# Kernel optimization log

Hardware: AMD Instinct MI355X
Metric: run time of the kernel (lower is better)

The kernel has to match this reference:

```python
"""Hybrid bidirectional backbone layer for a diffusion / flow-matching generator over latent tokens.

Each layer: adaLN-modulated RMSNorm -> ONE combined input projection whose columns are partitioned
among two parallel token mixers (HGRN2 gated linear recurrence with state expansion, scanned in
raster order; GLA gated linear attention with a low-rank data-dependent decay, scanned in
column-major order), both bidirectional and chunkwise, each widened Mamba-style with a SiLU gate
path; each branch is projected to D_MODEL, merged by per-channel sigmoid gates from the input,
then one output projection and a gated residual add. Context tokens form an un-noised prefix of
the same trunk: they are modulated by c_ctx, read only context, and every latent scan starts from
its direction's final context state. A final RMSNorm closes the trunk.

Inputs: x (BATCH, SEQ, D_MODEL), c (BATCH, D_MODEL), ctx (BATCH, CTX_LEN, D_MODEL), c_ctx (D_MODEL,)
plus per-layer parameters. Output: (BATCH, SEQ, D_MODEL) latent stream.
"""
import jax, jax.numpy as jnp
from jax import lax
import numpy as np

D_MODEL = 2048
BATCH = 2
SEQ = 8192
DEPTH = 1

GRID_W = 64
CTX_LEN = 256
CHUNK = 64
EPS = 1e-6
A_HEADS = 16
A_DK = 128
A_DV = 128
A_KW = A_HEADS * A_DK
A_VW = A_HEADS * A_DV
B_HEADS = 4
B_DK = 256
B_DV = 512
B_KW = B_HEADS * B_DK
B_VW = B_HEADS * B_DV
B_RANK = 16
GATE_NORMALIZER = 16.0
IN_COLS = (A_KW, A_VW, A_KW, A_KW, A_VW, B_KW, B_KW, B_VW, B_RANK, B_RANK, B_VW, D_MODEL, D_MODEL)
N_IN = sum(IN_COLS)


def rms_norm(x, g):
    xf = x.astype(jnp.float32)
    y = xf * lax.rsqrt(jnp.mean(xf * xf, axis=-1, keepdims=True) + EPS)
    return (y * g.astype(jnp.float32)).astype(x.dtype)


def heads(t, n_heads):
    b, l, w = t.shape
    return t.reshape(b, l, n_heads, w // n_heads).transpose(0, 2, 1, 3)


def unheads(t):
    b, h, l, d = t.shape
    return t.transpose(0, 2, 1, 3).reshape(b, l, h * d)


def to_colmajor(t):
    b, l, w = t.shape
    rows = l // GRID_W
    return t.reshape(b, rows, GRID_W, w).transpose(0, 2, 1, 3).reshape(b, l, w)


def from_colmajor(t):
    b, l, w = t.shape
    rows = l // GRID_W
    return t.reshape(b, GRID_W, rows, w).transpose(0, 2, 1, 3).reshape(b, l, w)


def identity(t):
    return t


def chunked_gated_scan(q, k, v, log_f, s0):
    """S_t = diag(exp(log_f_t)) S_{t-1} + k_t v_t^T ; o_t = S_t^T q_t, chunkwise over CHUNK tokens.
    q, k, log_f: (B, H, L, dk); v: (B, H, L, dv); s0: (B, H, dk, dv). Returns o (B, H, L, dv), S_L."""
    out_dtype = v.dtype
    b, h, l, dk = q.shape
    dv = v.shape[-1]
    n = l // CHUNK

    def chunks(t):
        return jnp.moveaxis(t.astype(jnp.float32).reshape(b, h, n, CHUNK, t.shape[-1]), 2, 0)

    incl = jnp.tril(jnp.ones((CHUNK, CHUNK), dtype=bool))[:, :, None]

    def step(state, inp):
        qc, kc, vc, lfc = inp
        cum = jnp.cumsum(lfc, axis=-2)
        o_inter = jnp.einsum('bhcd,bhde->bhce', qc * jnp.exp(cum), state)
        rel = cum[:, :, :, None, :] - cum[:, :, None, :, :]
        decay = jnp.exp(jnp.where(incl, rel, -jnp.inf))
        scores = jnp.einsum('bhid,bhjd,bhijd->bhij', qc, kc, decay)
        o_intra = jnp.einsum('bhij,bhje->bhie', scores, vc)
        last = cum[:, :, -1:, :]
        k_to_end = kc * jnp.exp(last - cum)
        new_state = jnp.exp(last[:, :, 0, :])[..., None] * state + jnp.einsum('bhcd,bhce->bhde', k_to_end, vc)
        return new_state, o_inter + o_intra

    s_final, o = lax.scan(step, s0.astype(jnp.float32), (chunks(q), chunks(k), chunks(v), chunks(log_f)))
    o = jnp.moveaxis(o, 0, 2).reshape(b, h, l, dv)
    return o.astype(out_dtype), s_final


def bidirectional_scan(q, k_fwd, k_bwd, v, lf_fwd, lf_bwd, s0_fwd, s0_bwd):
    o_f, s_f = chunked_gated_scan(q, k_fwd, v, lf_fwd, s0_fwd)
    o_b, s_b = chunked_gated_scan(jnp.flip(q, 2), jnp.flip(k_bwd, 2), jnp.flip(v, 2), jnp.flip(lf_bwd, 2), s0_bwd)
    return o_f + jnp.flip(o_b, 2), s_f, s_b


def group_rms_gate(o, n_heads, g, gate):
    b, l, w = o.shape
    of = o.astype(jnp.float32).reshape(b, l, n_heads, w // n_heads)
    of = of * lax.rsqrt(jnp.mean(of * of, axis=-1, keepdims=True) + EPS)
    return (of.reshape(b, l, w) * g.astype(jnp.float32)).astype(gate.dtype) * jax.nn.silu(gate)


def hybrid_mixer(h, w_in, lb, gk_w, gk_b, a_norm_g, b_norm_g, w_pa, w_pb, w_out, states, latent, with_output):
    split_at = [int(s) for s in np.cumsum(IN_COLS)[:-1]]
    (a_q, a_i, a_ff, a_fb, a_g, b_q, b_k, b_v, b_rf, b_rb, b_g, m_a, m_b) = jnp.split(
        jnp.einsum('bld,dn->bln', h, w_in), split_at, axis=-1)
    s_af0, s_ab0, s_bf0, s_bb0 = states

    lb = lb.astype(jnp.float32)
    f_f = lb[:A_KW] + (1.0 - lb[:A_KW]) * jax.nn.sigmoid(a_ff.astype(jnp.float32))
    f_b = lb[A_KW:] + (1.0 - lb[A_KW:]) * jax.nn.sigmoid(a_fb.astype(jnp.float32))
    o_a, s_af, s_ab = bidirectional_scan(
        heads(a_q, A_HEADS), heads(1.0 - f_f, A_HEADS), heads(1.0 - f_b, A_HEADS), heads(a_i, A_HEADS),
        heads(jnp.log(f_f), A_HEADS), heads(jnp.log(f_b), A_HEADS), s_af0, s_ab0)

    order, unorder = (to_colmajor, from_colmajor) if latent else (identity, identity)
    lf_bf = jax.nn.log_sigmoid(jnp.einsum('blr,rk->blk', b_rf, gk_w[0]).astype(jnp.float32)
                               + gk_b[0].astype(jnp.float32)) / GATE_NORMALIZER
    lf_bb = jax.nn.log_sigmoid(jnp.einsum('blr,rk->blk', b_rb, gk_w[1]).astype(jnp.float32)
                               + gk_b[1].astype(jnp.float32)) / GATE_NORMALIZER
    kb = heads(order(b_k), B_HEADS)
    o_b, s_bf, s_bb = bidirectional_scan(
        heads(order(b_q), B_HEADS) * (B_DK ** -0.5), kb, kb, heads(order(b_v), B_HEADS),
        heads(order(lf_bf), B_HEADS), heads(order(lf_bb), B_HEADS), s_bf0, s_bb0)
    new_states = (s_af, s_ab, s_bf, s_bb)
    if not with_output:
        return None, new_states

    o_a = group_rms_gate(unheads(o_a), A_HEADS, a_norm_g, a_g)
    o_b = group_rms_gate(unorder(unheads(o_b)), B_HEADS, b_norm_g, b_g)
    y = (jax.nn.sigmoid(m_a) * jnp.einsum('blv,vd->bld', o_a, w_pa)
         + jax.nn.sigmoid(m_b) * jnp.einsum('blv,vd->bld', o_b, w_pb))
    return jnp.einsum('bld,de->ble', y, w_out), new_states


def setup_inputs(seed: int = 0) -> dict:
    key = jax.random.key(seed)
    ks = jax.random.split(key, 20)
    f32 = jnp.float32
    nrm = lambda k, shape, s: jax.random.normal(k, shape, f32) * s
    return {
        'x': nrm(ks[0], (BATCH, SEQ, D_MODEL), 1.0),
        'c': nrm(ks[1], (BATCH, D_MODEL), 1.0),
        'ctx': nrm(ks[2], (BATCH, CTX_LEN, D_MODEL), 1.0),
        'c_ctx': nrm(ks[3], (D_MODEL,), 1.0),
        'w_ada': nrm(ks[4], (DEPTH, D_MODEL, 3 * D_MODEL), 0.5 * D_MODEL ** -0.5),
        'b_ada': nrm(ks[5], (DEPTH, 3 * D_MODEL), 0.01),
        'norm_g': 1.0 + nrm(ks[6], (DEPTH, D_MODEL), 0.1),
        'w_in': nrm(ks[7], (DEPTH, D_MODEL, N_IN), D_MODEL ** -0.5),
        'hgrn_lb_logits': nrm(ks[8], (DEPTH + 1, 2 * A_KW), 0.5),
        'gla_w_gk': nrm(ks[9], (DEPTH, 2, B_RANK, B_KW), B_RANK ** -0.5),
        'gla_b_gk': nrm(ks[10], (DEPTH, 2, B_KW), 0.1),
        'hgrn_onorm_g': 1.0 + nrm(ks[11], (DEPTH, A_VW), 0.1),
        'gla_onorm_g': 1.0 + nrm(ks[12], (DEPTH, B_VW), 0.1),
        'w_pa': nrm(ks[13], (DEPTH, A_VW, D_MODEL), A_VW ** -0.5),
        'w_pb': nrm(ks[14], (DEPTH, B_VW, D_MODEL), B_VW ** -0.5),
        'w_out': nrm(ks[15], (DEPTH, D_MODEL, D_MODEL), D_MODEL ** -0.5),
        'final_norm_g': 1.0 + nrm(ks[16], (D_MODEL,), 0.1),
    }


def reference(x, c, ctx, c_ctx, w_ada, b_ada, norm_g, w_in, hgrn_lb_logits, gla_w_gk, gla_b_gk,
              hgrn_onorm_g, gla_onorm_g, w_pa, w_pb, w_out, final_norm_g):
    b = x.shape[0]
    lower_bounds = jnp.cumsum(jax.nn.softmax(hgrn_lb_logits.astype(jnp.float32), axis=0), axis=0)
    for l in range(DEPTH):
        shift, scale, gate = jnp.split(jnp.einsum('bd,de->be', jax.nn.silu(c), w_ada[l]) + b_ada[l], 3, axis=-1)
        shift_c, scale_c, gate_c = jnp.split(jnp.einsum('d,de->e', jax.nn.silu(c_ctx), w_ada[l]) + b_ada[l], 3, axis=-1)
        params = (w_in[l], lower_bounds[l], gla_w_gk[l], gla_b_gk[l], hgrn_onorm_g[l], gla_onorm_g[l],
                  w_pa[l], w_pb[l], w_out[l])
        zero_states = (jnp.zeros((b, A_HEADS, A_DK, A_DV), jnp.float32), jnp.zeros((b, A_HEADS, A_DK, A_DV), jnp.float32),
                       jnp.zeros((b, B_HEADS, B_DK, B_DV), jnp.float32), jnp.zeros((b, B_HEADS, B_DK, B_DV), jnp.float32))
        last = l == DEPTH - 1
        h_ctx = rms_norm(ctx, norm_g[l]) * (1.0 + scale_c) + shift_c
        y_ctx, ctx_states = hybrid_mixer(h_ctx, *params, zero_states, latent=False, with_output=not last)
        h_x = rms_norm(x, norm_g[l]) * (1.0 + scale[:, None, :]) + shift[:, None, :]
        y_x, _ = hybrid_mixer(h_x, *params, ctx_states, latent=True, with_output=True)
        x = x + gate[:, None, :] * y_x
        if not last:
            ctx = ctx + gate_c * y_ctx
    return rms_norm(x, final_norm_g)
```

## Files before the change

### kernel.hip

```cpp
#include <hip/hip_runtime.h>
#include <cstdio>
#include <cstdint>

#define LAS __attribute__((address_space(3)))
typedef unsigned short u16;
typedef short bf16x8 __attribute__((ext_vector_type(8)));
typedef float f32x2 __attribute__((ext_vector_type(2)));
typedef float f32x4 __attribute__((ext_vector_type(4)));
typedef float f32x16 __attribute__((ext_vector_type(16)));
typedef unsigned u32x2 __attribute__((ext_vector_type(2)));
typedef unsigned u32x4 __attribute__((ext_vector_type(4)));
typedef __bf16 bf16x2_t __attribute__((ext_vector_type(2)));
typedef _Float16 f16x2_t __attribute__((ext_vector_type(2)));

constexpr int D = 2048, NB = 2, SEQ = 8192, LCTX = 256;
constexpr int M_LAT = NB * SEQ;
constexpr int M_ALL = M_LAT + NB * LCTX;
constexpr int N_IN = 20512;
constexpr int NCHUNK = M_ALL / 32;
constexpr float EPS = 1e-6f;
constexpr int NSCAN_ROWS = 12544;
constexpr int NGATE_ROWS = 8192;

constexpr size_t WS_BAR = 4096;
constexpr size_t WS_FLG = WS_BAR + 16384;
constexpr size_t WS_MOD = WS_FLG + 64 * 256 * 4 * 4;
constexpr size_t WS_SSO = WS_MOD + 3 * 6144 * 4;
constexpr size_t WS_SSA = WS_SSO + (size_t)M_LAT * 32 * 4;
constexpr size_t WS_SSB = WS_SSA + (size_t)M_LAT * 64 * 4;
constexpr size_t WS_WTG = WS_SSB + (size_t)M_LAT * 64 * 4;
constexpr size_t WS_H   = WS_WTG + (size_t)NGATE_ROWS * D * 2;
constexpr size_t WS_WTS = WS_H + (size_t)M_ALL * D * 2;
constexpr size_t WS_LFB = WS_WTS;
constexpr size_t WS_R   = WS_LFB + (size_t)2 * NCHUNK * 1024 * 32 * 2;
constexpr size_t WS_AQ  = WS_R + (size_t)NCHUNK * 32 * 32 * 4;
constexpr size_t WS_AV  = WS_AQ + (size_t)NCHUNK * 2048 * 32 * 2;
constexpr size_t WS_ALF = WS_AV + (size_t)NCHUNK * 2048 * 32 * 2;
constexpr size_t WS_BQ  = WS_ALF + (size_t)2 * NCHUNK * 2048 * 32 * 2;
// ... 216 lines not shown
                                w.x = pk_f16(t[0], t[1]); w.y = pk_f16(t[2], t[3]); w.z = pk_f16(t[4], t[5]); w.w = pk_f16(t[6], t[7]);
                            } else {
                                if (kind == 3) { v0 = v0 * 0.0625f; v1 = v1 * 0.0625f; }
                                w.x = pk_bf16(v0[0], v0[1]); w.y = pk_bf16(v0[2], v0[3]); w.z = pk_bf16(v1[0], v1[1]); w.w = pk_bf16(v1[2], v1[3]);
                            }
                            const int chs = (pn >= 32 && pn < 40) ? ((ch & ~255) | ((ch & 1) << 7) | ((ch & 255) >> 1)) : ch;
                            u16* dst = (u16*)(ws + base) + (((size_t)chunk * 4 + fq) * W + chs) * 8;
                            *(u32x4*)dst = w;
                        }
                    }
            }
    }
};

struct EpiGate {
    unsigned char* ws; u16* OA; u16* OB; const float* gain_a; const float* gain_b; const unsigned* adone;
    __device__ __forceinline__ void operator()(const AccT& acc, const pg8::Unit& u, int wr, int wc, int fr, int fq) const {
        const int pn = u.pn;
        const int row0 = u.pm * 256 + wr * 64 + fr;
        if (pn < 8 || pn >= 24) {
            unsigned spins = 0;
            while (__hip_atomic_load(adone, __ATOMIC_RELAXED, __HIP_MEMORY_SCOPE_AGENT) < 64u) { __builtin_amdgcn_s_sleep(8); if (++spins > (1u << 22)) break; }
            __builtin_amdgcn_fence(__ATOMIC_ACQUIRE, "agent");
        }
        if (pn >= 16) {
            u16* MG = (u16*)(ws + (pn < 24 ? WS_MGA : WS_MGB));
            const int col0 = ((pn - 16) & 7) * 256 + wc * 32 + 8 * fq;
#pragma unroll
            for (int ai = 0; ai < 2; ++ai)
#pragma unroll
                for (int m = 0; m < 4; ++m) { u16* rowp = MG + (size_t)(row0 + ai * 128 + m * 16) * 2048 + col0;
#pragma unroll
                    for (int bj = 0; bj < 2; ++bj) { const f32x4 v0 = acc[ai][bj][m][0], v1 = acc[ai][bj][m][1]; u32x4 w;
                        w.x = pk_bf16(sigmoidf_(v0[0]), sigmoidf_(v0[1])); w.y = pk_bf16(sigmoidf_(v0[2]), sigmoidf_(v0[3]));
                        w.z = pk_bf16(sigmoidf_(v1[0]), sigmoidf_(v1[1])); w.w = pk_bf16(sigmoidf_(v1[2]), sigmoidf_(v1[3]));
                        *(u32x4*)(rowp + bj * 128) = w; } }
        } else {
// ... 28 lines not shown
                        const u32x4 ov = *(const u32x4*)(rowp + bj * 4 * 1024);
                        const f32x4 a0 = acc[ai][bj][m][0], a1 = acc[ai][bj][m][1];
                        float o[8] = {bf_lo(ov.x), bf_hi(ov.x), bf_lo(ov.y), bf_hi(ov.y), bf_lo(ov.z), bf_hi(ov.z), bf_lo(ov.w), bf_hi(ov.w)};
                        float gt[8] = {a0[0], a0[1], a0[2], a0[3], a1[0], a1[1], a1[2], a1[3]};
                        float gg[8] = {g[bj][0][0], g[bj][0][1], g[bj][0][2], g[bj][0][3], g[bj][1][0], g[bj][1][1], g[bj][1][2], g[bj][1][3]};
#pragma unroll
                        for (int e = 0; e < 8; ++e) o[e] = (o[e] * rstd[bj] * gg[e]) * (gt[e] * sigmoidf_(gt[e]));
                        u32x4 w; w.x = pk_bf16(o[0], o[1]); w.y = pk_bf16(o[2], o[3]); w.z = pk_bf16(o[4], o[5]); w.w = pk_bf16(o[6], o[7]);
                        *(u32x4*)(rowp + bj * 4 * 1024) = w;
                    }
                }
        }
    }
};
constexpr int NAG_SCAN = 8;
struct SchedHelp {
    int id; int n_first; const char* A; const char* B;
    __device__ __forceinline__ bool next(int i, pg8::Unit& u) const {
        int pm, tile;
        if (i < n_first) { const int L = i * 128 + id; pm = L & 63; tile = 16 + (L >> 6); }
        else { const int L = (i - n_first) * 192 + id; if (L >= 512 + 64 * NAG_SCAN) return false;
            if (L < 512) { pm = L & 63; tile = 24 + (L >> 6); } else { pm = (L - 512) & 63; tile = (L - 512) >> 6; } }
        u.pm = pm; u.pn = tile; u.A = A + (size_t)pm * 256 * 4096; u.B = B + (size_t)tile * 256 * 4096; u.mode = 0u; u.hstepA = 128u * 4096u; u.kstepA = 128u;
        return true;
    }
};
struct SchedTiles {
    int G, c, tile0, nT; const char* A; const char* B;
    __device__ __forceinline__ bool next(int i, pg8::Unit& u) const {
        const int L = i * G + c;
        if (L >= 64 * nT) return false;
        u.pm = L & 63; u.pn = tile0 + (L >> 6); u.A = A + (size_t)u.pm * 256 * 4096; u.B = B + (size_t)u.pn * 256 * 4096; u.mode = 0u; u.hstepA = 128u * 4096u; u.kstepA = 128u;
        return true;
    }
};

template <int SECOND> struct EpiY {
// ... 136 lines not shown
    u16* WTP = (u16*)(p.ws + WS_WTP);
    for (int it = gw; it < 3 * 2048; it += NGW) {
        const int which = it >> 11, r = it & 2047;
        const float* W = which == 0 ? p.w_pa : (which == 1 ? p.w_pb : p.w_out);
        const int kb = r >> 6, cb = r & 63;
        transpose_item(W, 2048, cb * 32, kb * 64, WTP + (size_t)which * 2048 * 2048 + (size_t)(cb * 32) * 2048, scr, lane);
    }
    __syncthreads();
}

__device__ __forceinline__ void phase1(const Params& p) {
    const int tid = threadIdx.x, wid = tid >> 6, lane = tid & 63;
    const float* mod = (const float*)(p.ws + WS_MOD);
    u16* H = (u16*)(p.ws + WS_H);
    for (int i = blockIdx.x * 512 + tid; i < 64 * 256 * 4; i += gridDim.x * 512) ((unsigned*)(p.ws + WS_FLG))[i] = 0u;
    if (blockIdx.x == 0 && tid == 0) *(unsigned*)(p.ws + 256) = 0u;
    for (int m0 = 2 * (blockIdx.x * 8 + wid); m0 < M_ALL; m0 += 2 * gridDim.x * 8) {
        f32x4 xv[2][8]; float ss[2] = {0.f, 0.f};
#pragma unroll
        for (int rr = 0; rr < 2; ++rr) { const int m = m0 + rr;
            const float* src = (m < M_LAT) ? p.x + (size_t)m * D : p.ctx + (size_t)(m - M_LAT) * D;
            const f32x4* s4 = (const f32x4*)src + lane;
#pragma unroll
            for (int j = 0; j < 8; ++j) xv[rr][j] = s4[64 * j]; }
#pragma unroll
        for (int rr = 0; rr < 2; ++rr)
#pragma unroll
            for (int j = 0; j < 8; ++j) ss[rr] += (xv[rr][j][0] * xv[rr][j][0] + xv[rr][j][1] * xv[rr][j][1]) + (xv[rr][j][2] * xv[rr][j][2] + xv[rr][j][3] * xv[rr][j][3]);
#pragma unroll
        for (int rr = 0; rr < 2; ++rr) { const int m = m0 + rr;
            const int v = (m < M_LAT) ? (m >> 13) : 2;
// ... 14 lines not shown
    LAS float* rs = (LAS float*)lds;
    float w[2][2][16], bias[2][2];
#pragma unroll
    for (int d = 0; d < 2; ++d)
#pragma unroll
        for (int cc = 0; cc < 2; ++cc) { bias[d][cc] = p.gk_b[d * 1024 + cc * 512 + tid];
#pragma unroll
            for (int r = 0; r < 16; ++r) w[d][cc][r] = p.gk_w[(size_t)(d * 16 + r) * 1024 + cc * 512 + tid]; }
    int buf = 0;
    for (int chunk = blockIdx.x; chunk < NCHUNK; chunk += gridDim.x, buf ^= 1) {
        LAS float* rb = rs + buf * 1024;
        { const f32x2 v = *(const f32x2*)(R + (size_t)chunk * 1024 + 2 * tid); *(LAS f32x2*)(rb + 2 * tid) = v; }
        __syncthreads();
#pragma unroll
        for (int d = 0; d < 2; ++d)
#pragma unroll 1
            for (int t8 = 0; t8 < 4; ++t8) {
                float z[2][8];
#pragma unroll
                for (int cc = 0; cc < 2; ++cc)
#pragma unroll
                    for (int e = 0; e < 8; ++e) z[cc][e] = bias[d][cc];
#pragma unroll
                for (int r = 0; r < 16; ++r) {
                    LAS float* ra = rb + (d * 16 + r) * 32 + t8 * 8; asm volatile("" : "+v"(ra));
                    const f32x4 r0 = *(const LAS f32x4*)ra, r1 = *(const LAS f32x4*)(ra + 4);
#pragma unroll
                    for (int cc = 0; cc < 2; ++cc) { const float ww = w[d][cc][r];
#pragma unroll
                        for (int e = 0; e < 4; ++e) { z[cc][e] = __builtin_fmaf(r0[e], ww, z[cc][e]); z[cc][4 + e] = __builtin_fmaf(r1[e], ww, z[cc][4 + e]); } }
                }
#pragma unroll
                for (int cc = 0; cc < 2; ++cc) {
                    float zz[8];
#pragma unroll
                    for (int e = 0; e < 8; ++e) zz[e] = z[cc][e];
#pragma unroll
                    for (int e = 0; e < 8; ++e) { const float a = fabsf(zz[e]); zz[e] = (fminf(zz[e], 0.f) - __logf(1.0f + __expf(-a))) * (0.0625f * 1.4426950408889634f); }
                    u32x4 o; o.x = pk_f16(zz[0], zz[1]); o.y = pk_f16(zz[2], zz[3]); o.z = pk_f16(zz[4], zz[5]); o.w = pk_f16(zz[6], zz[7]);
                    const int ch = cc * 512 + tid, chs = (ch & ~255) | ((ch & 1) << 7) | ((ch & 255) >> 1);
                    *(u32x4*)(LFB + ((((size_t)d * NCHUNK + chunk) * 4 + t8) * 1024 + chs) * 8) = o;
                }
            }
    }
    __syncthreads();
}

__device__ __forceinline__ bf16x8 pack8(const f32x16& x, int s) {
    u32x4 pk; pk.x = pk_bf16(x[8 * s + 0], x[8 * s + 1]); pk.y = pk_bf16(x[8 * s + 2], x[8 * s + 3]); pk.z = pk_bf16(x[8 * s + 4], x[8 * s + 5]); pk.w = pk_bf16(x[8 * s + 6], x[8 * s + 7]);
    return __builtin_bit_cast(bf16x8, pk);
}
__device__ __forceinline__ unsigned rot16(unsigned x) { return (x >> 16) | (x << 16); }
template <int NW> __device__ __forceinline__ void maybe_rev(unsigned (&w)[NW], bool rev) {
    unsigned r[NW];
#pragma unroll
    for (int k = 0; k < NW; ++k) r[k] = rot16(w[NW - 1 - k]);
#pragma unroll
    for (int k = 0; k < NW; ++k) w[k] = rev ? r[k] : w[k];
// ... 2 lines not shown
__device__ __forceinline__ void ld16q(unsigned (&w)[8], const u16* p, size_t qstride) { const u32x4 a = *(const u32x4*)p, b = *(const u32x4*)(p + qstride); w[0] = a.x; w[1] = a.y; w[2] = a.z; w[3] = a.w; w[4] = b.x; w[5] = b.y; w[6] = b.z; w[7] = b.w; }
__device__ __forceinline__ void ld32(unsigned (&w)[16], const u16* p) {
#pragma unroll
    for (int k = 0; k < 4; ++k) { const u32x4 a = *(const u32x4*)(p + 8 * k); w[4 * k] = a.x; w[4 * k + 1] = a.y; w[4 * k + 2] = a.z; w[4 * k + 3] = a.w; }
}

#define DSR128(dst, addr, off) asm volatile("ds_read_b128 %0, %1 offset:%2" : "=v"(dst) : "v"(addr), "i"(off))
#define SBAR() do { asm volatile("s_waitcnt lgkmcnt(0)" ::: "memory"); __builtin_amdgcn_s_barrier(); asm volatile("" ::: "memory"); } while (0)
__device__ __forceinline__ f32x2 h2_sel(unsigned w0, unsigned w1, int hi) { return (f32x2){h_sel(w0, hi), h_sel(w1, hi)}; }
__device__ __forceinline__ f32x2 bf2_sel(unsigned w0, unsigned w1, int hi) { return (f32x2){bf_sel(w0, hi), bf_sel(w1, hi)}; }
#define GLD128(dst, ptr) asm volatile("global_load_dwordx4 %0, %1, off" : "=v"(dst) : "v"(ptr) : "memory")
#define GLD128_SC1(dst, ptr, off) asm volatile("global_load_dwordx4 %0, %1, off offset:%2 sc1" : "=v"(dst) : "v"(ptr), "i"(off) : "memory")
__device__ __forceinline__ unsigned wsel(const u32x4 (&v)[2], int w) { return v[w >> 2][w & 3]; }
__device__ __forceinline__ float vmul(float a, float b) { float r; asm("v_mul_f32_e32 %0, %1, %2" : "=v"(r) : "v"(a), "v"(b)); return r; }
__device__ __forceinline__ float vmul_v(float a, float b) { float r; asm volatile("v_mul_f32_e32 %0, %1, %2" : "=v"(r) : "v"(a), "v"(b)); return r; }
__device__ __forceinline__ float vmul_t(float a, float b) { float r; asm("s_nop 1\n\tv_mul_f32_e32 %0, %1, %2" : "=v"(r) : "v"(a), "v"(b)); return r; }
template <int DK, bool IS_A, int DIRC>
__device__ __forceinline__ void producer_loop(const Params& p, LAS unsigned char* lds, int b, int hh, int quarter, int pair, int pw, int ptid, int lane) {
    constexpr int QSTR = DK * 2 + 16, RSTR = 80;
    constexpr int OFF_KS = 32 * QSTR, OFF_KST = 2 * 32 * QSTR, OFF_VT = OFF_KST + DK * RSTR, OFF_DD = OFF_VT + 128 * RSTR, OFF_PD = OFF_DD + DK * 4, BUFB = OFF_PD + 4 * 32 * RSTR;
    constexpr int dir = DIRC;
    constexpr int NS = IS_A ? 6 : 14;
    const int h = lane >> 5, l31 = lane & 31;
    unsigned char* ws = p.ws;
    const u16* Qg = (const u16*)(ws + (IS_A ? WS_AQ : WS_BQ));
    const u16* Kg = (const u16*)(ws + WS_BK);
    const u16* Vg = (const u16*)(ws + (IS_A ? WS_AV : WS_BV));
    const u16* LFg = IS_A ? (const u16*)(ws + WS_ALF) + (size_t)dir * NCHUNK * 2048 * 32 : (const u16*)(ws + WS_LFB) + (size_t)dir * NCHUNK * 1024 * 32;
    unsigned* flg = (unsigned*)(ws + WS_FLG) + pair * 1024;
    const u16* Ogc = (const u16*)p.out + (IS_A ? 0 : (size_t)M_LAT * 2048);
// ... 58 lines not shown
    } else {
        const int cp = 32 * pw + l31, th = h;
        const int col = ptid & 127, thv = ptid >> 7;
#define LOAD_B(LF, QW, KW, VW, kk) do { const int kl_ = (kk) < 264 ? (kk) : 263; STEP_CHUNK(kl_, ic, lc, cidx); (void)lc; (void)ic; \
            const size_t eo = (((size_t)cidx * 4 + 2 * th) * 1024 + hh * 256 + cp) * 8; const size_t evv = (((size_t)cidx * 4 + 2 * thv) * 2048 + hh * 512 + quarter * 128 + col) * 8; \
            GLD128(LF[0][0], LFg + eo); GLD128(LF[0][1], LFg + eo + 1024 * 8); GLD128(LF[1][0], LFg + eo + 128 * 8); GLD128(LF[1][1], LFg + eo + 128 * 8 + 1024 * 8); \
            GLD128(KW[0][0], Kg + eo); GLD128(KW[0][1], Kg + eo + 1024 * 8); GLD128(KW[1][0], Kg + eo + 128 * 8); GLD128(KW[1][1], Kg + eo + 128 * 8 + 1024 * 8); \
            GLD128(QW[0][0], Qg + eo); GLD128(QW[0][1], Qg + eo + 1024 * 8); GLD128(QW[1][0], Qg + eo + 128 * 8); GLD128(QW[1][1], Qg + eo + 128 * 8 + 1024 * 8); \
            GLD128(VW[0], Vg + evv); GLD128(VW[1], Vg + evv + 2048 * 8); } while (0)
#define PROC_B(LF, QW, KW, VW, kk, PC, PN) do { \
            BUF_PTRS(kk) \
            PD_FIRST(kk, PC); \
            PD_ISSUE((kk) + 1, PN); \
            asm volatile("s_waitcnt vmcnt(18)" : "+v"(LF[0][0]), "+v"(LF[0][1]), "+v"(LF[1][0]), "+v"(LF[1][1]), "+v"(KW[0][0]), "+v"(KW[0][1]), "+v"(KW[1][0]), "+v"(KW[1][1]), \
                         "+v"(QW[0][0]), "+v"(QW[0][1]), "+v"(QW[1][0]), "+v"(QW[1][1]), "+v"(VW[0]), "+v"(VW[1]));     \
            float E0[16], E1[16]; float r0 = 1.f, r1 = 1.f; \
            _Pragma("unroll") for (int it_ = 0; it_ < 16; ++it_) { const int it = dir ? 15 - it_ : it_; \
                const float f0 = __builtin_amdgcn_exp2f(h_sel(wsel(LF[0], it >> 1), it & 1)), f1 = __builtin_amdgcn_exp2f(h_sel(wsel(LF[1], it >> 1), it & 1)); \
                r0 = vmul_t(r0, f0); r1 = vmul_t(r1, f1); E0[it] = r0; E1[it] = r1; } \
            const float o0 = __shfl_xor(r0, 32), o1 = __shfl_xor(r1, 32); \
            const bool tail = dir ? (th == 0) : (th == 1); \
            const float pre0 = tail ? o0 : 1.f, pre1 = tail ? o1 : 1.f; \
            unsigned kst0[8], kst1[8]; \
            _Pragma("unroll") for (int it = 0; it < 16; it += 2) { \
                float ka[2], kb[2]; \
                _Pragma("unroll") for (int e = 0; e < 2; ++e) { const int i2 = it + e; const float ev0 = vmul(E0[i2], pre0), ev1 = vmul(E1[i2], pre1); \
                    const float qs0 = vmul(bf_sel(wsel(QW[0], i2 >> 1), i2 & 1), ev0), qs1 = vmul(bf_sel(wsel(QW[1], i2 >> 1), i2 & 1), ev1); \
                    ka[e] = vmul_t(bf_sel(wsel(KW[0], i2 >> 1), i2 & 1), __builtin_amdgcn_rcpf(ev0)); kb[e] = vmul_t(bf_sel(wsel(KW[1], i2 >> 1), i2 & 1), __builtin_amdgcn_rcpf(ev1)); \
                    const int i = 16 * th + i2; \
                    *(LAS unsigned*)(QS + i * QSTR + cp * 4) = pk_bf16(qs0, qs1); \
                    *(LAS unsigned*)(KS + i * QSTR + cp * 4) = pk_bf16(ka[e], kb[e]); } \
                kst0[it >> 1] = pk_bf16(ka[0], ka[1]); kst1[it >> 1] = pk_bf16(kb[0], kb[1]); \
            } \
            if (tail) { *(LAS f32x2*)(DD + 2 * cp) = (f32x2){vmul(dir ? E0[0] : E0[15], pre0), vmul(dir ? E1[0] : E1[15], pre1)}; } \
            *(LAS u32x4*)(KST + (2 * cp) * RSTR + th * 32) = (u32x4){kst0[0], kst0[1], kst0[2], kst0[3]}; \
            *(LAS u32x4*)(KST + (2 * cp) * RSTR + th * 32 + 16) = (u32x4){kst0[4], kst0[5], kst0[6], kst0[7]}; \
            *(LAS u32x4*)(KST + (2 * cp + 1) * RSTR + th * 32) = (u32x4){kst1[0], kst1[1], kst1[2], kst1[3]}; \
            *(LAS u32x4*)(KST + (2 * cp + 1) * RSTR + th * 32 + 16) = (u32x4){kst1[4], kst1[5], kst1[6], kst1[7]}; \
            *(LAS u32x4*)(VT + col * RSTR + thv * 32) = VW[0]; \
            *(LAS u32x4*)(VT + col * RSTR + thv * 32 + 16) = VW[1]; \
            asm volatile("s_waitcnt vmcnt(16)" : "+v"(PC[0]), "+v"(PC[1]));     \
            PD_STORE(PC); \
        } while (0)
        static_assert(NS == 14 || IS_A, "wait counts");
        u32x4 lf0[2][2], q0_[2][2], k0_[2][2], v0_[2], lf1[2][2], q1_[2][2], k1_[2][2], v1_[2]; u32x4 pe[2], po[2];
        LOAD_B(lf0, q0_, k0_, v0_, 0); PD_ISSUE(0, pe); LOAD_B(lf1, q1_, k1_, v1_, 1);
#pragma unroll 1
        for (int k = 0; k < 264; k += 2) {
            PROC_B(lf0, q0_, k0_, v0_, k, pe, po); LOAD_B(lf0, q0_, k0_, v0_, k + 2); SBAR();
// ... 26 lines not shown
    const u16* Kg = (const u16*)(ws + WS_BK);
    const u16* Vg = (const u16*)(ws + (IS_A ? WS_AV : WS_BV));
    const u16* LFg = IS_A ? (const u16*)(ws + WS_ALF) + (size_t)dir * NCHUNK * 2048 * 32 : (const u16*)(ws + WS_LFB) + (size_t)dir * NCHUNK * 1024 * 32;
    unsigned* flg = (unsigned*)(ws + WS_FLG) + pair * 1024;
    const u16* Ogc = (const u16*)p.out + (IS_A ? 0 : (size_t)M_LAT * 2048);
#define STEP_CHUNK(k, is_ctx_, lc_, cidx_) const bool is_ctx_ = (k) < 8; const int lc_ = is_ctx_ ? (dir ? 7 - (k) : (k)) : (dir ? 263 - (k) : (k) - 8); const int cidx_ = is_ctx_ ? 512 + b * 8 + lc_ : b * 256 + lc_;
    if (wid >= 4) {
        const int pw = wid - 4, ptid = tid - 256;
        if (dir) producer_loop<DK, IS_A, 1>(p, lds, b, hh, quarter, pair, pw, ptid, lane);
        else producer_loop<DK, IS_A, 0>(p, lds, b, hh, quarter, pair, pw, ptid, lane);
        SBAR();
    } else {
        const int w = wid;
        u16* Og = (u16*)p.out + (IS_A ? 0 : (size_t)M_LAT * 2048);
        float* SSg = (float*)(ws + (IS_A ? WS_SSA : WS_SSB));
        const int ocol0 = IS_A ? hh * 128 + 32 * w : hh * 512 + quarter * 128 + 32 * w;
        const int sspart = IS_A ? hh * 4 + w : hh * 16 + quarter * 4 + w;
        const int prow = (l31 & 3) + 8 * ((l31 >> 2) & 1) + 4 * ((l31 >> 3) & 1) + 16 * (l31 >> 4);
        f32x16 S[NT];
#pragma unroll
        for (int t = 0; t < NT; ++t)
#pragma unroll
            for (int r = 0; r < 16; ++r) S[t][r] = 0.f;
        unsigned mk[2][4];
#pragma unroll
        for (int s2 = 0; s2 < 2; ++s2)
#pragma unroll
            for (int q = 0; q < 4; ++q) { const int r0 = 8 * s2 + 2 * q; const int j0 = (r0 & 3) + 8 * (r0 >> 2) + 4 * h, j1 = j0 + 1;
                const bool k0 = dir ? (j0 >= l31) : (j0 <= l31), k1 = dir ? (j1 >= l31) : (j1 <= l31);
                mk[s2][q] = (k0 ? 0xffffu : 0u) | (k1 ? 0xffff0000u : 0u); }
// ... 46 lines not shown
#pragma unroll
                for (int g = 0; g < 4; ++g) {
                    float o0 = OT[4 * g], o1 = OT[4 * g + 1], o2 = OT[4 * g + 2], o3 = OT[4 * g + 3];
                    if (fin) {
                        const u32x2 pvv = *(const LAS u32x2*)(orow + 16 * g); const unsigned lo = pvv.x, hi = pvv.y;
                        o0 += bf_lo(lo); o1 += bf_hi(lo); o2 += bf_lo(hi); o3 += bf_hi(hi);
                        ss += (o0 * o0 + o1 * o1) + (o2 * o2 + o3 * o3);
                    }
                    *(LAS u32x2*)(orow + 16 * g) = (u32x2){pk_bf16(o0, o1), pk_bf16(o2, o3)};
                }
                asm volatile("s_waitcnt lgkmcnt(0)" ::: "memory");
#pragma unroll
                for (int j = 0; j < 2; ++j) {
                    const u32x4 tv = *(const LAS u32x4*)(buf + OFF_PD + (w * 32 + 16 * j + (lane >> 2)) * RSTR + (lane & 3) * 16);
                    u16* dst = otile + j * 512 + lane * 8;
                    if (fin) *(u32x4*)dst = tv;
                    else asm volatile("global_store_dwordx4 %0, %1, off sc1\n\ts_nop 1" :: "v"(dst), "v"(tv) : "memory");
                }
                if (fin) { ss += __shfl_xor(ss, 32); if (h == 0) SSg[(size_t)row * 64 + sspart] = ss; }
            }
            {
                bf16x8 vf[2];
#pragma unroll
                for (int s2 = 0; s2 < 2; ++s2) vf[s2] = *(const LAS bf16x8*)(VT + (32 * w + l31) * RSTR + (16 * s2 + 8 * h) * 2);
                LAS unsigned char* ka = KST + prow * RSTR + 16 * h;
                LAS unsigned char* da = (LAS unsigned char*)(DD + 8 * h);
                u32x4 kf[2][2];
                DSR128(kf[0][0], ka, 0); DSR128(kf[0][1], ka, 32);
#define USTEP(t) if constexpr (NT > (t)) { constexpr int s_ = (t) & 1; \
                    if constexpr ((t) + 1 < NT) { DSR128(kf[s_ ^ 1][0], ka, 32 * RSTR * ((t) + 1)); DSR128(kf[s_ ^ 1][1], ka, 32 * RSTR * ((t) + 1) + 32); \
                        asm volatile("s_waitcnt lgkmcnt(2)" : "+v"(kf[s_][0]), "+v"(kf[s_][1])); } \
                    else asm volatile("s_waitcnt lgkmcnt(0)" : "+v"(kf[s_][0]), "+v"(kf[s_][1])); \
                    S[t] = __builtin_amdgcn_mfma_f32_32x32x16_bf16(__builtin_bit_cast(bf16x8, kf[s_][0]), vf[0], S[t], 0, 0, 0); \
                    S[t] = __builtin_amdgcn_mfma_f32_32x32x16_bf16(__builtin_bit_cast(bf16x8, kf[s_][1]), vf[1], S[t], 0, 0, 0); \
// ... 12 lines not shown
                DSTEP(0) DSTEP(1) DSTEP(2) DSTEP(3) DSTEP(4) DSTEP(5) DSTEP(6) DSTEP(7)
#undef DSTEP
            }
            constexpr int FLAG_LAG = 8;
            if (k >= 8 + FLAG_LAG && k < 135) {
                asm volatile("s_waitcnt vmcnt(24)" ::: "memory"); static_assert(FLAG_LAG * 3 == 24, "vmcnt literal");
                const int kp = k - FLAG_LAG; const int lcp = dir ? 263 - kp : kp - 8;
                if (lane == 0) __hip_atomic_store(flg + lcp * 4 + w, 1u, __ATOMIC_RELAXED, __HIP_MEMORY_SCOPE_AGENT);
            } else if (k == 135) {
                VM_WAIT();
                if (lane == 0) {
#pragma unroll
                    for (int q = 0; q <= FLAG_LAG; ++q) { const int kp = 135 - q; const int lcp = dir ? 263 - kp : kp - 8; __hip_atomic_store(flg + lcp * 4 + w, 1u, __ATOMIC_RELAXED, __HIP_MEMORY_SCOPE_AGENT); }
                }
            }
            SBAR();
        }
    }
#undef STEP_CHUNK
}

__device__ __forceinline__ void phase7(const Params& p) {
    const int tid = threadIdx.x, wid = tid >> 6, lane = tid & 63;
    const float* sso = (const float*)(p.ws + WS_SSO);
    for (int m0 = 2 * (blockIdx.x * 8 + wid); m0 < M_LAT; m0 += 2 * gridDim.x * 8) {
        f32x4 ov[2][8]; float sv[2];
#pragma unroll
        for (int rr = 0; rr < 2; ++rr) { const int m = m0 + rr; sv[rr] = (lane < 32) ? sso[(size_t)m * 32 + lane] : 0.f;
            const f32x4* o4 = (const f32x4*)(p.out + (size_t)m * D) + lane;
#pragma unroll
            for (int j = 0; j < 8; ++j) ov[rr][j] = o4[64 * j]; }
#pragma unroll
// ... 85 lines not shown
#define SEAM(k) do { if (IN(k) && IN((k) + 1)) xcd_barrier(xbar); } while (0)
#ifndef DUP_PHASE
#define DUP_PHASE -1
#endif
#define REP(k) for (int rep_ = 0; rep_ < ((k) == DUP_PHASE ? 2 : 1); ++rep_)
    if (IN(0)) REP(0) phase0(p, lds);
    SEAM(0);
    if (IN(1)) REP(1) phase1(p);
    SEAM(1);
    if (IN(2)) REP(2) { SchedScan S{G, c, (const char*)(ws + WS_H), (const char*)(ws + WS_WTS)}; EpiScan E{ws, p.lb_logits};
        pg8::gemm_phase<EpiScan, SchedScan, false, true, false>(lds, S, E); }
    SEAM(2);
    if (IN(3)) REP(3) phase2b(p, lds);
    SEAM(3);
    if (IN(4)) {
        unsigned* adone = (unsigned*)(ws + 256);
        EpiGate E{ws, (u16*)p.out, (u16*)p.out + (size_t)M_LAT * 2048, p.onorm_a, p.onorm_b, adone};
        if (c < 64) {
            scan_unit<128, true>(p, lds, c >> 5, (c >> 1) & 15, 0, c & 1, c >> 1);
            VM_WAIT(); __syncthreads();
            if (threadIdx.x == 0) { __builtin_amdgcn_fence(__ATOMIC_RELEASE, "agent"); VM_WAIT(); __hip_atomic_fetch_add(adone, 1u, __ATOMIC_RELAXED, __HIP_MEMORY_SCOPE_AGENT); }
            __syncthreads();
            SchedHelp S{128 + c, 0, (const char*)(ws + WS_H), (const char*)(ws + WS_WTG)};
            pg8::gemm_phase<EpiGate, SchedHelp, true, false, true>(lds, S, E);
        } else if (c < 128) { const int u = c - 64; scan_unit<256, false>(p, lds, u >> 5, (u >> 3) & 3, (u >> 1) & 3, u & 1, 32 + (u >> 1)); }
        else { SchedHelp S{c - 128, 4, (const char*)(ws + WS_H), (const char*)(ws + WS_WTG)};
            pg8::gemm_phase<EpiGate, SchedHelp, true, false, true>(lds, S, E); }
    }
    SEAM(4);
    if (IN(5)) { phase_wtp(p, lds);
        SchedTiles S{G, c, NAG_SCAN, 16 - NAG_SCAN, (const char*)(ws + WS_H), (const char*)(ws + WS_WTG)};
        EpiGate E{ws, (u16*)p.out, (u16*)p.out + (size_t)M_LAT * 2048, p.onorm_a, p.onorm_b, (const unsigned*)(ws + 256)};
        pg8::gemm_phase<EpiGate, SchedTiles, true, false, true>(lds, S, E); }
    SEAM(5);
    if (IN(6)) { SchedY S{G, c, (const char*)p.out, (const char*)p.out + (size_t)M_LAT * 2048 * 2, (const char*)(ws + WS_WTP)}; EpiY2 E{ws};
        pg8::gemm_phase<EpiY2, SchedY, true, false, true>(lds, S, E); }
    SEAM(6);
    if (IN(7)) REP(7) { SchedStd S{G, c, 8, (const char*)(ws + WS_Y), (const char*)(ws + WS_WTP) + (size_t)2 * 2048 * 4096, 0u};
        EpiOut E{p.x, p.out, (const float*)(ws + WS_MOD), (float*)(ws + WS_SSO)};
        pg8::gemm_phase<EpiOut, SchedStd, true, false, false>(lds, S, E); }
    SEAM(7);
    if (IN(8)) phase7(p);
#undef IN
#undef SEAM
}

#ifndef N_LAUNCHES
// ... 34 lines not shown
```

Baseline: 2.428 ms.

## Replace global scan-done barrier with per-panel flags and precompute log-decay cumsums

Replaces the single global counter that gate-GEMM epilogues waited on with per-row-panel completion counters, which the HGRN scan producers bump as each 256-row panel is finished. The helper GEMM schedule is reordered to visit panels in the order the bidirectional scans complete them, so the gate GEMM can overlap with the tail of the scan. The phase that writes log-decays now stores within-chunk prefix sums, so the scan producer uses plain exp and neg-exp instead of a serial product and reciprocal. This adds more fine-grained atomics and cache-bypass stores, and there is a risk of memory-ordering subtlety in the panel signalling.

After: 2.340 ms. 3.6% less time.

```diff
diff --git a/kernel.hip b/kernel.hip
--- a/kernel.hip
+++ b/kernel.hip
@@ -22,6 +22,7 @@
 constexpr int NSCAN_ROWS = 12544;
 constexpr int NGATE_ROWS = 8192;
 
+constexpr size_t WS_PDONE = 1024;
 constexpr size_t WS_BAR = 4096;
 constexpr size_t WS_FLG = WS_BAR + 16384;
 constexpr size_t WS_MOD = WS_FLG + 64 * 256 * 4 * 4;
@@ -268,13 +269,13 @@
 };
 
 struct EpiGate {
-    unsigned char* ws; u16* OA; u16* OB; const float* gain_a; const float* gain_b; const unsigned* adone;
+    unsigned char* ws; u16* OA; u16* OB; const float* gain_a; const float* gain_b; const unsigned* pdone;
     __device__ __forceinline__ void operator()(const AccT& acc, const pg8::Unit& u, int wr, int wc, int fr, int fq) const {
         const int pn = u.pn;
         const int row0 = u.pm * 256 + wr * 64 + fr;
         if (pn < 8 || pn >= 24) {
             unsigned spins = 0;
-            while (__hip_atomic_load(adone, __ATOMIC_RELAXED, __HIP_MEMORY_SCOPE_AGENT) < 64u) { __builtin_amdgcn_s_sleep(8); if (++spins > (1u << 22)) break; }
+            while (__hip_atomic_load(pdone + u.pm * 4, __ATOMIC_RELAXED, __HIP_MEMORY_SCOPE_AGENT) < 64u) { __builtin_amdgcn_s_sleep(8); if (++spins > (1u << 22)) break; }
             __builtin_amdgcn_fence(__ATOMIC_ACQUIRE, "agent");
         }
         if (pn >= 16) {
@@ -333,13 +334,17 @@
     }
 };
 constexpr int NAG_SCAN = 8;
+constexpr int NH_SHARED = 7;
 struct SchedHelp {
     int id; int n_first; const char* A; const char* B;
     __device__ __forceinline__ bool next(int i, pg8::Unit& u) const {
         int pm, tile;
         if (i < n_first) { const int L = i * 128 + id; pm = L & 63; tile = 16 + (L >> 6); }
-        else { const int L = (i - n_first) * 192 + id; if (L >= 512 + 64 * NAG_SCAN) return false;
-            if (L < 512) { pm = L & 63; tile = 24 + (L >> 6); } else { pm = (L - 512) & 63; tile = (L - 512) >> 6; } }
+        else { int L;
+            if (id < 128) { if (i - n_first >= NH_SHARED) return false; L = (i - n_first) * 128 + id; }
+            else { L = 128 * NH_SHARED + i * 64 + (id - 128); if (L >= 1024) return false; }
+            const int r = L >> 6, q = L & 63, ti = q >> 2, bb = q & 1, side = (q >> 1) & 1;
+            pm = bb * 32 + (side ? 16 + r : 15 - r); tile = ti < 8 ? ti : 24 + (ti - 8); }
         u.pm = pm; u.pn = tile; u.A = A + (size_t)pm * 256 * 4096; u.B = B + (size_t)tile * 256 * 4096; u.mode = 0u; u.hstepA = 128u * 4096u; u.kstepA = 128u;
         return true;
     }
@@ -506,7 +511,7 @@
     const float* mod = (const float*)(p.ws + WS_MOD);
     u16* H = (u16*)(p.ws + WS_H);
     for (int i = blockIdx.x * 512 + tid; i < 64 * 256 * 4; i += gridDim.x * 512) ((unsigned*)(p.ws + WS_FLG))[i] = 0u;
-    if (blockIdx.x == 0 && tid == 0) *(unsigned*)(p.ws + 256) = 0u;
+    if (blockIdx.x == 0 && tid < 64) ((unsigned*)(p.ws + WS_PDONE))[tid * 4] = 0u;
     for (int m0 = 2 * (blockIdx.x * 8 + wid); m0 < M_ALL; m0 += 2 * gridDim.x * 8) {
         f32x4 xv[2][8]; float ss[2] = {0.f, 0.f};
 #pragma unroll
@@ -551,8 +556,11 @@
         __syncthreads();
 #pragma unroll
         for (int d = 0; d < 2; ++d)
+        {
+            float run[2] = {0.f, 0.f};
 #pragma unroll 1
-            for (int t8 = 0; t8 < 4; ++t8) {
+            for (int t8i = 0; t8i < 4; ++t8i) {
+                const int t8 = d ? 3 - t8i : t8i;
                 float z[2][8];
 #pragma unroll
                 for (int cc = 0; cc < 2; ++cc)
@@ -574,11 +582,14 @@
                     for (int e = 0; e < 8; ++e) zz[e] = z[cc][e];
 #pragma unroll
                     for (int e = 0; e < 8; ++e) { const float a = fabsf(zz[e]); zz[e] = (fminf(zz[e], 0.f) - __logf(1.0f + __expf(-a))) * (0.0625f * 1.4426950408889634f); }
+#pragma unroll
+                    for (int e_ = 0; e_ < 8; ++e_) { const int e = d ? 7 - e_ : e_; run[cc] += zz[e]; zz[e] = run[cc]; }
                     u32x4 o; o.x = pk_f16(zz[0], zz[1]); o.y = pk_f16(zz[2], zz[3]); o.z = pk_f16(zz[4], zz[5]); o.w = pk_f16(zz[6], zz[7]);
                     const int ch = cc * 512 + tid, chs = (ch & ~255) | ((ch & 1) << 7) | ((ch & 255) >> 1);
                     *(u32x4*)(LFB + ((((size_t)d * NCHUNK + chunk) * 4 + t8) * 1024 + chs) * 8) = o;
                 }
             }
+        }
     }
     __syncthreads();
 }
@@ -611,6 +622,8 @@
 __device__ __forceinline__ unsigned wsel(const u32x4 (&v)[2], int w) { return v[w >> 2][w & 3]; }
 __device__ __forceinline__ float vmul(float a, float b) { float r; asm("v_mul_f32_e32 %0, %1, %2" : "=v"(r) : "v"(a), "v"(b)); return r; }
 __device__ __forceinline__ float vmul_v(float a, float b) { float r; asm volatile("v_mul_f32_e32 %0, %1, %2" : "=v"(r) : "v"(a), "v"(b)); return r; }
+#define VEXP(dst, src) asm volatile("v_exp_f32_e32 %0, %1" : "=v"(dst) : "v"(src))
+#define VEXPN(dst, src) asm volatile("v_exp_f32_e64 %0, -%1" : "=v"(dst) : "v"(src))
 __device__ __forceinline__ float vmul_t(float a, float b) { float r; asm("s_nop 1\n\tv_mul_f32_e32 %0, %1, %2" : "=v"(r) : "v"(a), "v"(b)); return r; }
 template <int DK, bool IS_A, int DIRC>
 __device__ __forceinline__ void producer_loop(const Params& p, LAS unsigned char* lds, int b, int hh, int quarter, int pair, int pw, int ptid, int lane) {
@@ -699,25 +712,24 @@
             PD_ISSUE((kk) + 1, PN); \
             asm volatile("s_waitcnt vmcnt(18)" : "+v"(LF[0][0]), "+v"(LF[0][1]), "+v"(LF[1][0]), "+v"(LF[1][1]), "+v"(KW[0][0]), "+v"(KW[0][1]), "+v"(KW[1][0]), "+v"(KW[1][1]), \
                          "+v"(QW[0][0]), "+v"(QW[0][1]), "+v"(QW[1][0]), "+v"(QW[1][1]), "+v"(VW[0]), "+v"(VW[1]));     \
-            float E0[16], E1[16]; float r0 = 1.f, r1 = 1.f; \
-            _Pragma("unroll") for (int it_ = 0; it_ < 16; ++it_) { const int it = dir ? 15 - it_ : it_; \
-                const float f0 = __builtin_amdgcn_exp2f(h_sel(wsel(LF[0], it >> 1), it & 1)), f1 = __builtin_amdgcn_exp2f(h_sel(wsel(LF[1], it >> 1), it & 1)); \
-                r0 = vmul_t(r0, f0); r1 = vmul_t(r1, f1); E0[it] = r0; E1[it] = r1; } \
-            const float o0 = __shfl_xor(r0, 32), o1 = __shfl_xor(r1, 32); \
             const bool tail = dir ? (th == 0) : (th == 1); \
-            const float pre0 = tail ? o0 : 1.f, pre1 = tail ? o1 : 1.f; \
-            unsigned kst0[8], kst1[8]; \
-            _Pragma("unroll") for (int it = 0; it < 16; it += 2) { \
-                float ka[2], kb[2]; \
-                _Pragma("unroll") for (int e = 0; e < 2; ++e) { const int i2 = it + e; const float ev0 = vmul(E0[i2], pre0), ev1 = vmul(E1[i2], pre1); \
-                    const float qs0 = vmul(bf_sel(wsel(QW[0], i2 >> 1), i2 & 1), ev0), qs1 = vmul(bf_sel(wsel(QW[1], i2 >> 1), i2 & 1), ev1); \
-                    ka[e] = vmul_t(bf_sel(wsel(KW[0], i2 >> 1), i2 & 1), __builtin_amdgcn_rcpf(ev0)); kb[e] = vmul_t(bf_sel(wsel(KW[1], i2 >> 1), i2 & 1), __builtin_amdgcn_rcpf(ev1)); \
-                    const int i = 16 * th + i2; \
-                    *(LAS unsigned*)(QS + i * QSTR + cp * 4) = pk_bf16(qs0, qs1); \
-                    *(LAS unsigned*)(KS + i * QSTR + cp * 4) = pk_bf16(ka[e], kb[e]); } \
-                kst0[it >> 1] = pk_bf16(ka[0], ka[1]); kst1[it >> 1] = pk_bf16(kb[0], kb[1]); \
+            unsigned kst0[8], kst1[8]; float dd0 = 0.f, dd1 = 0.f; \
+            float en0, in0, en1, in1;     \
+            { const float c0 = h_sel(wsel(LF[0], 0), 0), c1 = h_sel(wsel(LF[1], 0), 0); VEXP(en0, c0); VEXPN(in0, c0); VEXP(en1, c1); VEXPN(in1, c1); } \
+            float kap = 0.f, kbp = 0.f; \
+            _Pragma("unroll") for (int it = 0; it < 16; ++it) { \
+                const float e0 = en0, i0 = in0, e1 = en1, i1 = in1; \
+                if (it < 15) { const float c0 = h_sel(wsel(LF[0], (it + 1) >> 1), (it + 1) & 1), c1 = h_sel(wsel(LF[1], (it + 1) >> 1), (it + 1) & 1); VEXP(en0, c0); VEXPN(in0, c0); VEXP(en1, c1); VEXPN(in1, c1); } \
+                if (it == (dir ? 0 : 15)) { dd0 = e0; dd1 = e1; } \
+                const float qs0 = vmul_v(bf_sel(wsel(QW[0], it >> 1), it & 1), e0), qs1 = vmul_v(bf_sel(wsel(QW[1], it >> 1), it & 1), e1); \
+                const float ka = vmul_v(bf_sel(wsel(KW[0], it >> 1), it & 1), i0), kb = vmul_v(bf_sel(wsel(KW[1], it >> 1), it & 1), i1); \
+                const int i = 16 * th + it; \
+                *(LAS unsigned*)(QS + i * QSTR + cp * 4) = pk_bf16(qs0, qs1); \
+                *(LAS unsigned*)(KS + i * QSTR + cp * 4) = pk_bf16(ka, kb); \
+                if (it & 1) { kst0[it >> 1] = pk_bf16(kap, ka); kst1[it >> 1] = pk_bf16(kbp, kb); } \
+                kap = ka; kbp = kb; \
             } \
-            if (tail) { *(LAS f32x2*)(DD + 2 * cp) = (f32x2){vmul(dir ? E0[0] : E0[15], pre0), vmul(dir ? E1[0] : E1[15], pre1)}; } \
+            if (tail) { *(LAS f32x2*)(DD + 2 * cp) = (f32x2){dd0, dd1}; } \
             *(LAS u32x4*)(KST + (2 * cp) * RSTR + th * 32) = (u32x4){kst0[0], kst0[1], kst0[2], kst0[3]}; \
             *(LAS u32x4*)(KST + (2 * cp) * RSTR + th * 32 + 16) = (u32x4){kst0[4], kst0[5], kst0[6], kst0[7]}; \
             *(LAS u32x4*)(KST + (2 * cp + 1) * RSTR + th * 32) = (u32x4){kst1[0], kst1[1], kst1[2], kst1[3]}; \
@@ -774,6 +786,7 @@
         const int w = wid;
         u16* Og = (u16*)p.out + (IS_A ? 0 : (size_t)M_LAT * 2048);
         float* SSg = (float*)(ws + (IS_A ? WS_SSA : WS_SSB));
+        unsigned* pdone = (unsigned*)(ws + WS_PDONE); (void)pdone; constexpr int PANEL_LAG = 4;
         const int ocol0 = IS_A ? hh * 128 + 32 * w : hh * 512 + quarter * 128 + 32 * w;
         const int sspart = IS_A ? hh * 4 + w : hh * 16 + quarter * 4 + w;
         const int prow = (l31 & 3) + 8 * ((l31 >> 2) & 1) + 4 * ((l31 >> 3) & 1) + 16 * (l31 >> 4);
@@ -850,10 +863,11 @@
                 for (int j = 0; j < 2; ++j) {
                     const u32x4 tv = *(const LAS u32x4*)(buf + OFF_PD + (w * 32 + 16 * j + (lane >> 2)) * RSTR + (lane & 3) * 16);
                     u16* dst = otile + j * 512 + lane * 8;
-                    if (fin) *(u32x4*)dst = tv;
+                    if (fin && !IS_A) *(u32x4*)dst = tv;
                     else asm volatile("global_store_dwordx4 %0, %1, off sc1\n\ts_nop 1" :: "v"(dst), "v"(tv) : "memory");
                 }
-                if (fin) { ss += __shfl_xor(ss, 32); if (h == 0) SSg[(size_t)row * 64 + sspart] = ss; }
+                if (fin) { ss += __shfl_xor(ss, 32);
+                    if (h == 0) { float* sp = SSg + (size_t)row * 64 + sspart; if (IS_A) asm volatile("global_store_dword %0, %1, off sc1" :: "v"(sp), "v"(ss) : "memory"); else *sp = ss; } }
             }
             {
                 bf16x8 vf[2];
@@ -896,8 +910,16 @@
                     for (int q = 0; q <= FLAG_LAG; ++q) { const int kp = 135 - q; const int lcp = dir ? 263 - kp : kp - 8; __hip_atomic_store(flg + lcp * 4 + w, 1u, __ATOMIC_RELAXED, __HIP_MEMORY_SCOPE_AGENT); }
                 }
             }
+            if (IS_A && k >= 136 + PANEL_LAG) {
+                const int kd = k - PANEL_LAG; const int lcd = dir ? 263 - kd : kd - 8;
+                if ((lcd & 7) == (dir ? 0 : 7)) {
+                    asm volatile("s_waitcnt vmcnt(12)" ::: "memory"); static_assert(PANEL_LAG * 3 == 12, "vmcnt literal");
+                    if (lane == 0) __hip_atomic_fetch_add(pdone + (b * 32 + (lcd >> 3)) * 4, 1u, __ATOMIC_RELAXED, __HIP_MEMORY_SCOPE_AGENT);
+                }
+            }
             SBAR();
         }
+        if (IS_A) { VM_WAIT(); if (lane == 0) __hip_atomic_fetch_add(pdone + (b * 32 + (dir ? 0 : 31)) * 4, 1u, __ATOMIC_RELAXED, __HIP_MEMORY_SCOPE_AGENT); }
     }
 #undef STEP_CHUNK
 }
@@ -1013,12 +1035,9 @@
     if (IN(3)) REP(3) phase2b(p, lds);
     SEAM(3);
     if (IN(4)) {
-        unsigned* adone = (unsigned*)(ws + 256);
-        EpiGate E{ws, (u16*)p.out, (u16*)p.out + (size_t)M_LAT * 2048, p.onorm_a, p.onorm_b, adone};
+        EpiGate E{ws, (u16*)p.out, (u16*)p.out + (size_t)M_LAT * 2048, p.onorm_a, p.onorm_b, (const unsigned*)(ws + WS_PDONE)};
         if (c < 64) {
             scan_unit<128, true>(p, lds, c >> 5, (c >> 1) & 15, 0, c & 1, c >> 1);
-            VM_WAIT(); __syncthreads();
-            if (threadIdx.x == 0) { __builtin_amdgcn_fence(__ATOMIC_RELEASE, "agent"); VM_WAIT(); __hip_atomic_fetch_add(adone, 1u, __ATOMIC_RELAXED, __HIP_MEMORY_SCOPE_AGENT); }
             __syncthreads();
             SchedHelp S{128 + c, 0, (const char*)(ws + WS_H), (const char*)(ws + WS_WTG)};
             pg8::gemm_phase<EpiGate, SchedHelp, true, false, true>(lds, S, E);
@@ -1029,7 +1048,7 @@
     SEAM(4);
     if (IN(5)) { phase_wtp(p, lds);
         SchedTiles S{G, c, NAG_SCAN, 16 - NAG_SCAN, (const char*)(ws + WS_H), (const char*)(ws + WS_WTG)};
-        EpiGate E{ws, (u16*)p.out, (u16*)p.out + (size_t)M_LAT * 2048, p.onorm_a, p.onorm_b, (const unsigned*)(ws + 256)};
+        EpiGate E{ws, (u16*)p.out, (u16*)p.out + (size_t)M_LAT * 2048, p.onorm_a, p.onorm_b, (const unsigned*)(ws + WS_PDONE)};
         pg8::gemm_phase<EpiGate, SchedTiles, true, false, true>(lds, S, E); }
     SEAM(5);
     if (IN(6)) { SchedY S{G, c, (const char*)p.out, (const char*)p.out + (size_t)M_LAT * 2048 * 2, (const char*)(ws + WS_WTP)}; EpiY2 E{ws};
```
